# Optimization experiments

Measured on AMD Instinct MI355X. Metric: run time of the kernel, lower is better.

Reference implementation:

```python
"""Hybrid decoder trunk: two chunked gMLP spatial-gating layers followed by two
sliding-window GQA layers with attention sinks that share one YOCO-style K/V.

Input  x: (BATCH, SEQ, D_MODEL) float32
Output  : (BATCH, SEQ, D_MODEL) float32
"""
import math
import jax, jax.numpy as jnp
from jax import lax
import numpy as np

D_MODEL = 2048
BATCH = 4
SEQ = 2048
DEPTH = 4

N_A_LAYERS = DEPTH // 2
N_B_LAYERS = DEPTH - N_A_LAYERS
CHUNK = 128
A_GROUPS = 8
A_HALF = D_MODEL
HEAD_DIM = 64
N_HEADS = D_MODEL // HEAD_DIM
N_KV_HEADS = N_HEADS // 8
WINDOW = 128
BLOCK = WINDOW
N_BUCKETS = 32
MAX_DISTANCE = 128
D_FF = ((8 * D_MODEL // 3 + 255) // 256) * 256
RMS_EPS = 1e-5
NEG_INF = -1e30


def rmsnorm(x, g):
    x32 = x.astype(jnp.float32)
    y = x32 * lax.rsqrt(jnp.mean(x32 * x32, axis=-1, keepdims=True) + RMS_EPS)
    return (y * g.astype(jnp.float32)).astype(x.dtype)


def swiglu(x, w_gate, w_up, w_down):
    return (jax.nn.silu(x @ w_gate) * (x @ w_up)) @ w_down


def gmlp_mixer(xn, w_in, norm_v, w_s, b_s, w_out):
    """Chunked causal spatial gating: out = (u * (tril(W_s) v + b)) W_out."""
    B, S, _ = xn.shape
    n_chunks = S // CHUNK
    z = jax.nn.gelu(xn @ w_in)
    u, v = jnp.split(z, 2, axis=-1)
    v = rmsnorm(v, norm_v)
    v = v.reshape(B, n_chunks, CHUNK, A_GROUPS, A_HALF // A_GROUPS)
    w_causal = jnp.tril(w_s)
    s = jnp.einsum('gts,bcsgd->bctgd', w_causal, v) + b_s.T[None, None, :, :, None]
    gated = u * s.reshape(B, S, A_HALF)
    return gated @ w_out


def t5_bucket(dist):
    """Causal T5 bucketing of non-negative distances q - k."""
    max_exact = N_BUCKETS // 2
    is_small = dist < max_exact
    d = jnp.maximum(dist, 1).astype(jnp.float32)
    large = max_exact + (jnp.log(d / max_exact) / math.log(MAX_DISTANCE / max_exact)
                         * (N_BUCKETS - max_exact)).astype(jnp.int32)
    large = jnp.minimum(large, N_BUCKETS - 1)
    return jnp.where(is_small, dist, large)


def banded_sink_attention(q, k, v, sinks, rel_bias):
    """Sliding-window GQA in banded blocks with per-head sink logits and T5 bias.
    q: (B, S, N_HEADS, HEAD_DIM); k, v: (B, S, N_KV_HEADS, HEAD_DIM)."""
    B, S = q.shape[0], q.shape[1]
    nb = S // BLOCK
    grp = N_HEADS // N_KV_HEADS
    qb = q.reshape(B, nb, BLOCK, N_KV_HEADS, grp, HEAD_DIM).astype(jnp.float32)

    def band(t):
        tp = jnp.pad(t, ((0, 0), (BLOCK, 0), (0, 0), (0, 0)))
        prev = tp[:, :S].reshape(B, nb, BLOCK, N_KV_HEADS, HEAD_DIM)
        cur = t.reshape(B, nb, BLOCK, N_KV_HEADS, HEAD_DIM)
        return jnp.concatenate([prev, cur], axis=2)

    kb = band(k).astype(jnp.float32)
    vb = band(v)
    scores = jnp.einsum('bcqhgd,bckhd->bchgqk', qb, kb) / math.sqrt(HEAD_DIM)

    dist = np.arange(BLOCK)[:, None] + BLOCK - np.arange(2 * BLOCK)[None, :]
    in_window = (dist >= 0) & (dist < WINDOW)
    bucket = t5_bucket(jnp.asarray(np.clip(dist, 0, None), dtype=jnp.int32))
    bias = rel_bias[bucket].astype(jnp.float32)
    bias = bias.transpose(2, 0, 1).reshape(N_KV_HEADS, grp, BLOCK, 2 * BLOCK)
    key_exists = (np.arange(nb)[:, None] * BLOCK - BLOCK + np.arange(2 * BLOCK)[None, :]) >= 0
    mask = in_window[None] & key_exists[:, None, :]
    mask = jnp.asarray(mask)[None, :, None, None]
    scores = jnp.where(mask, scores + bias, NEG_INF)

    sink = sinks.astype(jnp.float32).reshape(N_KV_HEADS, grp)[None, None, :, :, None, None]
    m = jnp.maximum(scores.max(axis=-1, keepdims=True), sink)
    p = jnp.exp(scores - m)
    denom = p.sum(axis=-1, keepdims=True) + jnp.exp(sink - m)
    probs = (p / denom).astype(v.dtype)
    out = jnp.einsum('bchgqk,bckhd->bcqhgd', probs, vb)
    return out.reshape(B, S, N_HEADS * HEAD_DIM)


def setup_inputs(seed: int = 0) -> dict:
    key = jax.random.key(seed)
    ks = jax.random.split(key, 24)
    f32 = jnp.float32
    out_scale = (2.0 * DEPTH) ** -0.5

    def nrm(k, shape, scale):
        return jax.random.normal(k, shape, f32) * scale

    kv_dim = 2 * N_KV_HEADS * HEAD_DIM
    return {
        "x": nrm(ks[0], (BATCH, SEQ, D_MODEL), 1.0),
        "mix_norm": 1.0 + nrm(ks[1], (DEPTH, D_MODEL), 0.1),
        "ffn_norm": 1.0 + nrm(ks[2], (DEPTH, D_MODEL), 0.1),
        "a_w_in": nrm(ks[3], (N_A_LAYERS, D_MODEL, 2 * A_HALF), D_MODEL ** -0.5),
        "a_norm_v": 1.0 + nrm(ks[4], (N_A_LAYERS, A_HALF), 0.1),
        "a_w_s": nrm(ks[5], (N_A_LAYERS, A_GROUPS, CHUNK, CHUNK), CHUNK ** -0.5),
        "a_b_s": 1.0 + nrm(ks[6], (N_A_LAYERS, A_GROUPS, CHUNK), 0.1),
        "a_w_out": nrm(ks[7], (N_A_LAYERS, A_HALF, D_MODEL), A_HALF ** -0.5 * out_scale),
        "kv_norm": 1.0 + nrm(ks[8], (D_MODEL,), 0.1),
        "w_kv": nrm(ks[9], (D_MODEL, kv_dim), D_MODEL ** -0.5),
        "b_kv": nrm(ks[10], (kv_dim,), 0.02),
        "b_w_q": nrm(ks[11], (N_B_LAYERS, D_MODEL, N_HEADS * HEAD_DIM), D_MODEL ** -0.5),
        "b_b_q": nrm(ks[12], (N_B_LAYERS, N_HEADS * HEAD_DIM), 0.02),
        "b_sinks": nrm(ks[13], (N_B_LAYERS, N_HEADS), 1.0),
        "b_w_o": nrm(ks[14], (N_B_LAYERS, N_HEADS * HEAD_DIM, D_MODEL), (N_HEADS * HEAD_DIM) ** -0.5 * out_scale),
        "b_b_o": nrm(ks[15], (N_B_LAYERS, D_MODEL), 0.02),
        "rel_bias": nrm(ks[16], (N_BUCKETS, N_HEADS), 0.5),
        "ffn_w_gate": nrm(ks[17], (DEPTH, D_MODEL, D_FF), D_MODEL ** -0.5),
        "ffn_w_up": nrm(ks[18], (DEPTH, D_MODEL, D_FF), D_MODEL ** -0.5),
        "ffn_w_down": nrm(ks[19], (DEPTH, D_FF, D_MODEL), D_FF ** -0.5 * out_scale),
        "final_norm": 1.0 + nrm(ks[20], (D_MODEL,), 0.1),
    }


def reference(x, mix_norm, ffn_norm, a_w_in, a_norm_v, a_w_s, a_b_s, a_w_out,
              kv_norm, w_kv, b_kv, b_w_q, b_b_q, b_sinks, b_w_o, b_b_o, rel_bias,
              ffn_w_gate, ffn_w_up, ffn_w_down, final_norm):
    B, S, _ = x.shape
    h = x
    k_shared = None
    v_shared = None
    for layer in range(DEPTH):
        xn = rmsnorm(h, mix_norm[layer])
        if layer < N_A_LAYERS:
            i = layer
            h = h + gmlp_mixer(xn, a_w_in[i], a_norm_v[i], a_w_s[i], a_b_s[i], a_w_out[i])
        else:
            i = layer - N_A_LAYERS
            q = (xn @ b_w_q[i] + b_b_q[i]).reshape(B, S, N_HEADS, HEAD_DIM)
            attn = banded_sink_attention(q, k_shared, v_shared, b_sinks[i], rel_bias)
            h = h + attn @ b_w_o[i] + b_b_o[i]
        h = h + swiglu(rmsnorm(h, ffn_norm[layer]), ffn_w_gate[layer], ffn_w_up[layer], ffn_w_down[layer])
        if layer == N_A_LAYERS - 1:
            kv = rmsnorm(h, kv_norm) @ w_kv + b_kv
            k_flat, v_flat = jnp.split(kv, 2, axis=-1)
            k_shared = k_flat.reshape(B, S, N_KV_HEADS, HEAD_DIM)
            v_shared = v_flat.reshape(B, S, N_KV_HEADS, HEAD_DIM)
    return rmsnorm(h, final_norm)
```

## Files before the change

### kernel.hip

```cpp
#include <hip/hip_runtime.h>
#include <hip/hip_cooperative_groups.h>
#include <cstdio>
#include <cstdint>
namespace cg = cooperative_groups;
#ifndef MK_COOP
#define MK_COOP 1
#endif
#ifndef MK_SPLIT
#define MK_SPLIT 0
#endif
#ifndef MK_LAZY
#define MK_LAZY 1
#endif
#ifndef MK_RESID
#define MK_RESID 1
#endif
__device__ __forceinline__ int opaque_tid() { int t = threadIdx.x; asm volatile("" : "+v"(t)); return t; }
#ifndef MK_F16
#define MK_F16 0
#endif
typedef _Float16 h16x2_t __attribute__((ext_vector_type(2)));
typedef _Float16 h16x8_t __attribute__((ext_vector_type(8)));
typedef short s16x8_t __attribute__((ext_vector_type(8)));
typedef float f32x4_t __attribute__((ext_vector_type(4)));
__device__ __forceinline__ unsigned pkh16(float lo, float hi) { unsigned r; asm volatile("v_cvt_pk_f16_f32 %0, %1, %2" : "=v"(r) : "v"(lo), "v"(hi)); return r; }
__device__ __forceinline__ float unpkh_lo(unsigned w) { return (float)__builtin_bit_cast(h16x2_t, w)[0]; }
__device__ __forceinline__ float unpkh_hi(unsigned w) { return (float)__builtin_bit_cast(h16x2_t, w)[1]; }
#if MK_F16
__device__ __forceinline__ unsigned pk16(float lo, float hi) { unsigned r; asm volatile("v_cvt_pk_f16_f32 %0, %1, %2" : "=v"(r) : "v"(lo), "v"(hi)); return r; }
__device__ __forceinline__ float unpk_lo(unsigned w) { return (float)__builtin_bit_cast(h16x2_t, w)[0]; }
__device__ __forceinline__ float unpk_hi(unsigned w) { return (float)__builtin_bit_cast(h16x2_t, w)[1]; }
__device__ __forceinline__ f32x4_t mfma16(s16x8_t a, s16x8_t b, f32x4_t c, int, int, int) { return __builtin_amdgcn_mfma_f32_16x16x32_f16(__builtin_bit_cast(h16x8_t, a), __builtin_bit_cast(h16x8_t, b), c, 0, 0, 0); }
#else
__device__ __forceinline__ unsigned pk16(float lo, float hi) { unsigned r; asm volatile("v_cvt_pk_bf16_f32 %0, %1, %2" : "=v"(r) : "v"(lo), "v"(hi)); return r; }
__device__ __forceinline__ float unpk_lo(unsigned w) { return __uint_as_float(w << 16); }
__device__ __forceinline__ float unpk_hi(unsigned w) { return __uint_as_float(w & 0xffff0000u); }
__device__ __forceinline__ f32x4_t mfma16(s16x8_t a, s16x8_t b, f32x4_t c, int, int, int) { return __builtin_amdgcn_mfma_f32_16x16x32_bf16(a, b, c, 0, 0, 0); }
#endif
namespace pg8 {
#define PG8_LAS __attribute__((address_space(3)))
typedef unsigned short bf16_t;
typedef short bf16x8 __attribute__((ext_vector_type(8)));
typedef float f32x4 __attribute__((ext_vector_type(4)));
typedef unsigned u32x4 __attribute__((ext_vector_type(4)));
constexpr int BM = 256, BK = 64, HALF = 128, HTB = HALF * BK * 2  , STAGE_BYTES = 8 * HTB, NXCD = 8, WGM = 4;

__host__ __device__ __forceinline__ int lds_byte(int r, int c) { const int st = (r >> 4) * 2 + (c >> 5), rr = r & 15, cc = c & 31, ob = rr * 64 + cc * 2; return st * 1024 + (ob ^ (((ob >> 9) & 1) << 5)); }
__host__ __device__ __forceinline__ void stage_rc(int b, int& R, int& C) { const int st = b / 1024, sb = b % 1024, swz = sb ^ (((sb >> 9) & 1) << 5); R = (st >> 1) * 16 + swz / 64; C = (st & 1) * 32 + (swz % 64) / 2; }
__host__ __device__ __forceinline__ int perm32(int rho) { const int n = rho >> 4, i = rho & 15; return 8 * (i >> 2) + 4 * n + (i & 3); }

struct Unit { int pm, pn, kp, slot; };
struct Gemm { const bf16_t* A; const bf16_t* Bt; int M, N, K, nt; };

struct StaticOrder {
    int nM, nN, nwg, G, c, limit;
    __host__ __device__ void init(int M, int N, int G_, int c_) { nM = M / BM; nN = N / BM; nwg = nM * nN; G = G_; c = c_; limit = nwg; }
    __host__ __device__ void map(int L, Unit& u) const {
        int wgid = L; { const int q = nwg / NXCD, r = nwg % NXCD, xcd = wgid % NXCD, off = wgid / NXCD; wgid = (xcd < r ? xcd * (q + 1) : r * (q + 1) + (xcd - r) * q) + off; }
        const int nig = WGM * nN, gid = wgid / nig, fm = gid * WGM, gsz = (nM - fm) < WGM ? (nM - fm) : WGM;
        u.pm = fm + ((wgid % nig) % gsz); u.pn = (wgid % nig) / gsz; u.kp = 0; u.slot = 0;
    }
    __host__ __device__ bool next(int i, Unit& u) const {
        const long L = (long)i * G + c; if (L >= limit) return false;
        map((int)L, u); u.slot = i; return true;
    }
// ... 388 lines not shown
            }
        }
        if constexpr (ALIGN_EPI) { if (wr == 0) PG8_BAR; }
        if constexpr (!Epi::AFTER_DRAIN) { E(acc, cur, wr, wc, fr, fq); S.done(cur); }
        if (!has_next) break;
#pragma unroll
        for (int a = 0; a < 2; ++a)
#pragma unroll
            for (int b = 0; b < 2; ++b)
#pragma unroll
                for (int m = 0; m < 4; ++m)
#pragma unroll
                    for (int n = 0; n < 2; ++n) acc[a][b][m][n] = (f32x4){0.f, 0.f, 0.f, 0.f};
        cur = nxt; cA = nA; cB = nB; ++ui;
        if constexpr (ALIGN_EPI) { if (wr == 1) PG8_BAR; }
    }
    PG8_WAIT_V(0);
    if constexpr (!ALIGN_EPI) { if (wr == 0) PG8_BAR; }
    PG8_BAR;
    if constexpr (Epi::AFTER_DRAIN) { E.fused(acc, cur, wr, wc, fr, fq, lds, wid, lane); S.done(cur); }
#undef PG8_SA
#undef PG8_SB
#undef PG8_STAGE
#undef PG8_LDA
#undef PG8_LDB
#undef PG8_MMA
#undef PG8_WAIT_V
#undef PG8_WAIT_L
#undef PG8_BAR
#undef PG8_SCHED
}
}

constexpr int M = 8192, DM = 2048, SEQ = 2048, DFF = 5632, NH = 32, NKV = 4, HD = 64;
constexpr int NWAVES = 8, NTHREADS = 512;
constexpr size_t MiB = 1u << 20;
constexpr size_t WS_HSTAT = 1 * MiB, WS_VSTAT = 2 * MiB;
constexpr size_t WS_AIN = 4 * MiB;
constexpr size_t WS_AOUT = 36 * MiB;
constexpr size_t WS_FUP = 52 * MiB;
constexpr size_t WS_FDN = 228 * MiB;
constexpr size_t WS_Q0 = 316 * MiB;
constexpr size_t WS_Q1 = 326 * MiB;
constexpr size_t WS_WO = 334 * MiB;
constexpr size_t WS_HB = 350 * MiB;
constexpr size_t WS_B1 = 382 * MiB;
constexpr size_t WS_B2 = 414 * MiB;
constexpr size_t WS_B3 = 446 * MiB;
constexpr size_t WS_ACT = 478 * MiB;
constexpr size_t WS_KV = 566 * MiB;
constexpr size_t WS_LO = 638 * MiB;
constexpr size_t WS_XB = 574 * MiB;
constexpr size_t WS_END = 670 * MiB;
constexpr size_t CTL_FLAGS = 32768;
constexpr int LDS_BYTES = 147456;
constexpr int N_PHASES = 22;
constexpr int TAB_OFF = 131072;
constexpr int MISC_OFF = 140 * 1024;
constexpr size_t CTL_ZERO_BYTES = 65536;

#define LAS __attribute__((address_space(3)))
#define KAS __attribute__((address_space(4)))
typedef const float* cfp;
typedef const KAS cfp* kin_t;
typedef unsigned short bf16;
typedef unsigned v4u __attribute__((ext_vector_type(4)));
typedef unsigned v2u __attribute__((ext_vector_type(2)));
typedef float f32x4 __attribute__((ext_vector_type(4)));
typedef short bf16x8 __attribute__((ext_vector_type(8)));
#define LDS_WAIT() asm volatile("s_waitcnt lgkmcnt(0)" ::: "memory")
__device__ __forceinline__ unsigned pk2(float lo, float hi) { return pg8::cvt_pk_bf16(lo, hi); }
__device__ __forceinline__ float bf2f(unsigned short b) { return __uint_as_float((unsigned)b << 16); }
__device__ __forceinline__ float wave_sum(float v) {
#pragma unroll
    for (int o = 1; o < 64; o <<= 1) v += __shfl_xor(v, o);
    return v;
}

#define XB_TMO      128
#define XB_XCNT(j)  (256  + 64 * (j))
#define XB_XSUB(j)  (1280 + 64 * (j))
#define XB_XGEN(j)  (2304 + 64 * (j))
#define XB_TOP      3328
#define XB_TOPGEN   3392
#define XCD_BAR_WORDS 3456
#define XB_SPIN_CAP (1u << 18)

__device__ __forceinline__ unsigned xb_ld(unsigned* p)              { return __hip_atomic_load(p, __ATOMIC_RELAXED, __HIP_MEMORY_SCOPE_AGENT); }
__device__ __forceinline__ unsigned xb_add(unsigned* p, unsigned v) { return __hip_atomic_fetch_add(p, v, __ATOMIC_RELAXED, __HIP_MEMORY_SCOPE_AGENT); }
__device__ __forceinline__ unsigned xb_xcc_id() { return (unsigned)__builtin_amdgcn_s_getreg((3 << 11) | 20) & 0xFu; }
#define XB_SPIN(cond, bar) do { unsigned _sp = 0; while (cond) { __builtin_amdgcn_s_sleep(1); \
    if ((++_sp & 255u) == 0u) { if (xb_ld(&(bar)[XB_TMO])) break; if (_sp > XB_SPIN_CAP) { atomicAdd(&(bar)[XB_TMO], 1u); break; } } } } while (0)

struct XcdBarrier {
    unsigned* bar; unsigned x;
    volatile LAS unsigned* st;
};

__device__ __forceinline__ XcdBarrier xcd_barrier_post(unsigned* bar, volatile LAS unsigned* st) {
    XcdBarrier b; b.bar = bar; b.x = xb_xcc_id(); b.st = st;
    if (threadIdx.x == 0) (void)xb_add(&bar[XB_XCNT(b.x)], 1u);
    return b;
}
__device__ __forceinline__ void xcd_barrier_complete(unsigned* bar, unsigned x, unsigned& nloc, unsigned& nx) {
    const unsigned G = gridDim.x * gridDim.y * gridDim.z;
    unsigned sum, cnt, mine, sp = 0u;
    for (;;) {
        sum = 0u; cnt = 0u; mine = 0u;
#pragma unroll
        for (unsigned j = 0; j < 16; ++j) { const unsigned c = xb_ld(&bar[XB_XCNT(j)]); sum += c; cnt += (c > 0u) ? 1u : 0u; mine = (j == x) ? c : mine; }
        if (sum == G) break;
        __builtin_amdgcn_s_sleep(1);
        if ((++sp & 255u) == 0u) { if (xb_ld(&bar[XB_TMO])) break; if (sp > XB_SPIN_CAP) { atomicAdd(&bar[XB_TMO], 1u); break; } }
    }
    nloc = mine > 0u ? mine : 1u; nx = cnt > 0u ? cnt : 1u;
}

__device__ __forceinline__ void xcd_barrier(const XcdBarrier& b) {
    asm volatile("s_waitcnt vmcnt(0)" ::: "memory");
    __syncthreads();
    if (threadIdx.x == 0) {
        unsigned* bar = b.bar;
        __builtin_amdgcn_s_waitcnt(0);
        unsigned nloc = b.st[0], nx = b.st[1];
        if (nloc == 0u) { xcd_barrier_complete(bar, b.x, nloc, nx); b.st[0] = nloc; b.st[1] = nx; }
        const unsigned old = xb_add(&bar[XB_XSUB(b.x)], 1u);
        const unsigned gen = old / nloc;
        if (old + 1u == (gen + 1u) * nloc) {
            __builtin_amdgcn_fence(__ATOMIC_RELEASE, "agent");
            asm volatile("s_waitcnt vmcnt(0)" ::: "memory");
            const unsigned og = xb_add(&bar[XB_TOP], 1u);
            const unsigned tg = og / nx;
            if (og + 1u == (tg + 1u) * nx) xb_add(&bar[XB_TOPGEN], 1u);
            else XB_SPIN(xb_ld(&bar[XB_TOPGEN]) == tg, bar);
            __builtin_amdgcn_fence(__ATOMIC_ACQUIRE, "agent");
            xb_add(&bar[XB_XGEN(b.x)], 1u);
            asm volatile("s_waitcnt vmcnt(0)" ::: "memory");
        } else {
            XB_SPIN(xb_ld(&bar[XB_XGEN(b.x)]) == gen, bar);
            __builtin_amdgcn_fence(__ATOMIC_ACQUIRE, "agent");
            asm volatile("s_waitcnt vmcnt(0)" ::: "memory");
        }
    }
    __syncthreads();
}

__device__ __forceinline__ void tr_item(const float* W, int K, int N, bf16* WT, int k0, int n0, int drow0, const float* gain, LAS float* scr, int lane) {
    const int lr = lane >> 4, lc = 4 * (lane & 15);
    f32x4 wv[16];
#pragma unroll
    for (int i = 0; i < 16; ++i) wv[i] = *(const f32x4*)(W + (size_t)(k0 + 4 * i + lr) * N + n0 + lc);
#pragma unroll
    for (int i = 0; i < 16; ++i) { LAS float* d = scr + (4 * i + lr) * 65 + lc; d[0] = wv[i][0]; d[1] = wv[i][1]; d[2] = wv[i][2]; d[3] = wv[i][3]; }
    LDS_WAIT();
    const int c = lane & 7;
    f32x4 g0 = {1.f, 1.f, 1.f, 1.f}, g1 = {1.f, 1.f, 1.f, 1.f};
    if (gain) { g0 = *(const f32x4*)(gain + k0 + 8 * c); g1 = *(const f32x4*)(gain + k0 + 8 * c + 4); }
#pragma unroll
    for (int j = 0; j < 8; ++j) {
        const int n = (lane >> 3) + 8 * j; const LAS float* s = scr + (8 * c) * 65 + n;
        v4u o; o.x = pk2(s[0 * 65] * g0[0], s[1 * 65] * g0[1]); o.y = pk2(s[2 * 65] * g0[2], s[3 * 65] * g0[3]);
        o.z = pk2(s[4 * 65] * g1[0], s[5 * 65] * g1[1]); o.w = pk2(s[6 * 65] * g1[2], s[7 * 65] * g1[3]);
        *(v4u*)(WT + (size_t)(drow0 + n) * K + k0 + 8 * c) = o;
    }
    LDS_WAIT();
}
__device__ __forceinline__ void tr_mat(const float* W, int K, int N, bf16* WT, int item, const float* gain, int mode  , LAS float* scr, int lane) {
    const int nblk = N >> 6; const int kb = item / nblk, nb = item - kb * nblk; const int n0 = nb * 64;
    int drow0 = n0;
    if (mode) drow0 = (n0 >> 7) * 256 + (n0 & 127) + (mode == 2 ? 128 : 0);
    tr_item(W, K, N, WT, kb * 64, n0, drow0, gain, scr, lane);
}

__device__ __forceinline__ int mat_items(int id) { return id < 2 ? 32 * 64 : id < 4 ? 32 * 32 : id < 16 ? 32 * 88 : id == 16 ? 32 * 8 : 32 * 32; }
__device__ __forceinline__ void convert_item(int id, int r, kin_t in, unsigned char* ws, LAS float* scr, int lane) {
    const float* mixn = in[1]; const float* ffnn = in[2];
    if (id < 2) tr_mat(in[3] + (size_t)id * DM * 4096, DM, 4096, (bf16*)(ws + WS_AIN + (size_t)id * 16 * MiB), r, mixn + id * DM, 0, scr, lane);
    else if (id < 4) tr_mat(in[7] + (size_t)(id - 2) * DM * DM, DM, DM, (bf16*)(ws + WS_AOUT + (size_t)(id - 2) * 8 * MiB), r, nullptr, 0, scr, lane);
    else if (id < 8) tr_mat(in[17] + (size_t)(id - 4) * DM * DFF, DM, DFF, (bf16*)(ws + WS_FUP + (size_t)(id - 4) * 44 * MiB), r, ffnn + (id - 4) * DM, 1, scr, lane);
    else if (id < 12) tr_mat(in[18] + (size_t)(id - 8) * DM * DFF, DM, DFF, (bf16*)(ws + WS_FUP + (size_t)(id - 8) * 44 * MiB), r, ffnn + (id - 8) * DM, 2, scr, lane);
    else if (id < 16) tr_mat(in[19] + (size_t)(id - 12) * DFF * DM, DFF, DM, (bf16*)(ws + WS_FDN + (size_t)(id - 12) * 22 * MiB), r, nullptr, 0, scr, lane);
    else if (id == 16) tr_mat(in[9], DM, 512, (bf16*)(ws + WS_Q0) + (size_t)2048 * DM, r, in[8], 0, scr, lane);
    else if (id < 19) tr_mat(in[11] + (size_t)(id - 17) * DM * DM, DM, DM, (bf16*)(ws + (id == 18 ? WS_Q1 : WS_Q0)), r, mixn + (2 + id - 17) * DM, 0, scr, lane);
    else tr_mat(in[14] + (size_t)(id - 19) * DM * DM, DM, DM, (bf16*)(ws + WS_WO + (size_t)(id - 19) * 8 * MiB), r, nullptr, 0, scr, lane);
}
__device__ __forceinline__ void convert_set(LAS unsigned char* lds, kin_t in, unsigned char* ws, unsigned long long set, int widx, int nworkers) {
    const int tid = opaque_tid(), lane = tid & 63, wave = __builtin_amdgcn_readfirstlane(tid >> 6);
    LAS float* scr = (LAS float*)(lds + wave * 16640);
    int base = 0;
    for (; (set & 31ull) != 31ull; set >>= 5) {
        const int id = (int)(set & 31ull), n = mat_items(id);
        int start = (widx - base) % nworkers; if (start < 0) start += nworkers;
        for (int r = start; r < n; r += nworkers) convert_item(id, r, in, ws, scr, lane);
        base += n;
    }
}
#define MSET1(a) ((unsigned long long)(a) | (31ull << 5))
#define MSET3(a, b, c) ((unsigned long long)(a) | ((unsigned long long)(b) << 5) | ((unsigned long long)(c) << 10) | (31ull << 15))
#define MSET4(a, b, c, d) ((unsigned long long)(a) | ((unsigned long long)(b) << 5) | ((unsigned long long)(c) << 10) | ((unsigned long long)(d) << 15) | (31ull << 20))
#define MSET7(a, b, c, d, e, f, g) ((unsigned long long)(a) | ((unsigned long long)(b) << 5) | ((unsigned long long)(c) << 10) | ((unsigned long long)(d) << 15) | ((unsigned long long)(e) << 20) | ((unsigned long long)(f) << 25) | ((unsigned long long)(g) << 30) | (31ull << 35))
#if MK_LAZY
#define MSET5(a, b, c, d, e) ((unsigned long long)(a) | ((unsigned long long)(b) << 5) | ((unsigned long long)(c) << 10) | ((unsigned long long)(d) << 15) | ((unsigned long long)(e) << 20) | (31ull << 25))
constexpr unsigned long long SET_PRO = MSET4(0, 2, 4, 8);
constexpr unsigned long long SET_PH4 = MSET5(12, 1, 3, 9, 5), SET_PH9 = MSET4(13, 17, 16, 19), SET_PH11 = MSET3(6, 10, 7), SET_PH14 = MSET4(14, 18, 20, 11), SET_PH19 = MSET1(15);
#endif
__device__ __forceinline__ void tail_convert(LAS unsigned char* lds, kin_t in, unsigned char* ws, unsigned long long set, int nunits, int blk, int nblk) {
    const int nfull = nunits % nblk;
    if (blk < nfull) return;
    const int wave = __builtin_amdgcn_readfirstlane(threadIdx.x >> 6);
    convert_set(lds, in, ws, set, (blk - nfull) * NWAVES + wave, (nblk - nfull) * NWAVES);
}

__device__ __forceinline__ void prologue_phase(LAS unsigned char* lds, kin_t in, float* H, unsigned char* ws, int blk, int nblk) {
    const int tid = opaque_tid(), lane = tid & 63, wave = __builtin_amdgcn_readfirstlane(tid >> 6);
    const int gw = blk * NWAVES + wave, NGW = nblk * NWAVES;
#if MK_LAZY
    convert_set(lds, in, ws, SET_PRO, gw, NGW);
#else
    for (int id = 0; id < 21; ++id) convert_set(lds, in, ws, MSET1(id), gw, NGW);
#endif
    const float* x = in[0]; bf16* HB = (bf16*)(ws + WS_HB); float* hstats = (float*)(ws + WS_HSTAT);
    for (int m = gw; m < M; m += NGW) {
        const f32x4* xr = (const f32x4*)(x + (size_t)m * DM) + lane;
        v2u* hb = (v2u*)(HB + (size_t)m * DM) + lane;
        f32x4 v[8]; float s = 0.f;
#pragma unroll
        for (int j = 0; j < 8; ++j) { v[j] = xr[64 * j]; s += (v[j][0] * v[j][0] + v[j][1] * v[j][1]) + (v[j][2] * v[j][2] + v[j][3] * v[j][3]); }
        const float tot = wave_sum(s);
#pragma unroll
        for (int j = 0; j < 8; ++j) { v2u o; o.x = pk2(v[j][0], v[j][1]); o.y = pk2(v[j][2], v[j][3]); hb[64 * j] = o;
            if (MK_RESID == 3) { v2u l; l.x = pkh16(v[j][0], v[j][1]); l.y = pkh16(v[j][2], v[j][3]); ((v2u*)((bf16*)(ws + WS_LO) + (size_t)m * DM))[lane + 64 * j] = l; }
            if (MK_RESID == 2) { v2u l; l.x = pk2(v[j][0] - unpk_lo(o.x), v[j][1] - unpk_hi(o.x)); l.y = pk2(v[j][2] - unpk_lo(o.y), v[j][3] - unpk_hi(o.y)); ((v2u*)((bf16*)(ws + WS_LO) + (size_t)m * DM))[lane + 64 * j] = l; } }
        if (lane < 32) hstats[(size_t)m * 32 + lane] = (lane == 0) ? tot : 0.f;
    }
}

__device__ __forceinline__ void final_phase(float* H, const bf16* HB, const bf16* LO, const float* hstats, const float* fn, int blk, int nblk) {
    const int tid = opaque_tid(), lane = tid & 63, wave = tid >> 6;
    const int gw = blk * NWAVES + wave, NGW = nblk * NWAVES;
    if (MK_RESID == 0) {
        f32x4 g[8];
#pragma unroll
        for (int j = 0; j < 8; ++j) g[j] = ((const f32x4*)fn)[lane + 64 * j];
        for (int m = gw; m < M; m += NGW) {
            const float p = (lane < 32) ? hstats[(size_t)m * 32 + lane] : 0.f;
            const float rstd = rsqrtf(wave_sum(p) * (1.0f / 2048.0f) + 1e-5f);
            f32x4* hr = (f32x4*)(H + (size_t)m * DM) + lane;
#pragma unroll
            for (int j = 0; j < 8; ++j) { f32x4 v = hr[64 * j]; v = v * rstd * g[j]; hr[64 * j] = v; }
        }
    } else {
        f32x4 g[4][2];
#pragma unroll
        for (int j = 0; j < 4; ++j) { g[j][0] = ((const f32x4*)fn)[2 * (lane + 64 * j)]; g[j][1] = ((const f32x4*)fn)[2 * (lane + 64 * j) + 1]; }
        for (int m = gw; m < M; m += NGW) {
            v4u hb[4], lo[4];
#pragma unroll
            for (int j = 0; j < 4; ++j) { hb[j] = ((const v4u*)((MK_RESID == 3 ? LO : HB) + (size_t)m * DM))[lane + 64 * j]; if (MK_RESID == 2) lo[j] = ((const v4u*)(LO + (size_t)m * DM))[lane + 64 * j]; }
            const float p = (lane < 32) ? hstats[(size_t)m * 32 + lane] : 0.f;
            const float rstd = rsqrtf(wave_sum(p) * (1.0f / 2048.0f) + 1e-5f);
            f32x4* orow = (f32x4*)(H + (size_t)m * DM);
#pragma unroll
            for (int j = 0; j < 4; ++j) {
                f32x4 a, b; if (MK_RESID == 3) pg8::h8_to_f32(hb[j], a, b); else pg8::bf8_to_f32(hb[j], a, b);
                if (MK_RESID == 2) { f32x4 c, d; pg8::bf8_to_f32(lo[j], c, d); a = a + c; b = b + d; }
                orow[2 * (lane + 64 * j)] = a * rstd * g[j][0]; orow[2 * (lane + 64 * j) + 1] = b * rstd * g[j][1];
            }
        }
    }
}

constexpr int G_RV = 0, G_WC = 1024, G_WCP = 272, G_VT = 36864, G_VTP = 528;
__device__ __forceinline__ void gate_phase(LAS unsigned char* lds, const bf16* U, const bf16* V, bf16* G, const float* vstats, const float* Ws, const float* bs, const float* gnorm, int blk, int nblk) {
    const int tid = opaque_tid(), lane = tid & 63, wid = __builtin_amdgcn_readfirstlane(tid >> 6), l15 = lane & 15, fq = lane >> 4;
    LAS float* RV = (LAS float*)(lds + G_RV);
    for (int unit = blk; unit < 512; unit += nblk) {
        const int chunk = unit >> 3, g = unit & 7, R0 = chunk * 128;
        const int srow = tid >> 2, sq = tid & 3;
        const f32x4* sp = (const f32x4*)(vstats + (size_t)(R0 + srow) * 32 + sq * 8);
        const f32x4 sa = sp[0], sb = sp[1];
        v4u val[8]; f32x4 wsv[8]; v2u uu[8][2]; f32x4 gn[2]; float bb[8];
#pragma unroll
        for (int i = 0; i < 8; ++i) { const int idx = i * NTHREADS + tid, s_ = idx >> 5, dc = (idx & 31) * 8; val[i] = *(const v4u*)(V + (size_t)(R0 + s_) * DM + g * 256 + dc); }
#pragma unroll
        for (int i = 0; i < 8; ++i) { const int idx = i * NTHREADS + tid, t = idx >> 5, s4 = (idx & 31) * 4; wsv[i] = *(const f32x4*)(Ws + (size_t)(g * 128 + t) * 128 + s4); }
#pragma unroll
        for (int nt = 0; nt < 2; ++nt) {
            const int col = g * 256 + 32 * wid + 16 * nt + 4 * fq;
            gn[nt] = *(const f32x4*)(gnorm + col);
#pragma unroll
            for (int mt = 0; mt < 8; ++mt) uu[mt][nt] = *(const v2u*)(U + (size_t)(R0 + 16 * mt + l15) * DM + col);
        }
#pragma unroll
        for (int mt = 0; mt < 8; ++mt) bb[mt] = bs[g * 128 + 16 * mt + l15];
        {
            float s_ = ((sa[0] + sa[1]) + (sa[2] + sa[3])) + ((sb[0] + sb[1]) + (sb[2] + sb[3]));
            s_ += __shfl_xor(s_, 1); s_ += __shfl_xor(s_, 2);
            if (sq == 0) RV[srow] = rsqrtf(s_ * (1.0f / 2048.0f) + 1e-5f);
        }
#pragma unroll
        for (int i = 0; i < 8; ++i) { const int idx = i * NTHREADS + tid, s_ = idx >> 5, dc = (idx & 31) * 8; *(LAS v4u*)(lds + G_VT + s_ * G_VTP + dc * 2) = val[i]; }
        __syncthreads();
#pragma unroll
        for (int i = 0; i < 8; ++i) {
            const int idx = i * NTHREADS + tid, t = idx >> 5, s4 = (idx & 31) * 4;
            f32x4 w = wsv[i];
            const f32x4 r = *(const LAS f32x4*)(RV + s4);
#pragma unroll
            for (int e = 0; e < 4; ++e) w[e] = (s4 + e <= t) ? w[e] * r[e] : 0.f;
            v2u o; o.x = pk2(w[0], w[1]); o.y = pk2(w[2], w[3]);
            *(LAS v2u*)(lds + G_WC + t * G_WCP + s4 * 2) = o;
        }
        __syncthreads();
        f32x4 acc[8][2];
#pragma unroll
        for (int mt = 0; mt < 8; ++mt) { acc[mt][0] = (f32x4){0.f, 0.f, 0.f, 0.f}; acc[mt][1] = (f32x4){0.f, 0.f, 0.f, 0.f}; }
#pragma unroll
        for (int ks = 0; ks < 4; ++ks) {
            bf16x8 vf[2];
#pragma unroll
            for (int nt = 0; nt < 2; ++nt)
#pragma unroll
                for (int j = 0; j < 8; ++j)
                    vf[nt][j] = (short)*(const LAS unsigned short*)(lds + G_VT + (32 * ks + 8 * fq + j) * G_VTP + (32 * wid + 16 * nt + l15) * 2);
#pragma unroll
            for (int mt = 0; mt < 8; ++mt) {
                if (2 * ks < mt + 1) {
                    const bf16x8 wf = *(const LAS bf16x8*)(lds + G_WC + (16 * mt + l15) * G_WCP + (32 * ks + 8 * fq) * 2);
                    acc[mt][0] = mfma16(vf[0], wf, acc[mt][0], 0, 0, 0);
                    acc[mt][1] = mfma16(vf[1], wf, acc[mt][1], 0, 0, 0);
                }
            }
        }
#pragma unroll
        for (int nt = 0; nt < 2; ++nt) {
            const int col = g * 256 + 32 * wid + 16 * nt + 4 * fq;
#pragma unroll
            for (int mt = 0; mt < 8; ++mt) {
                const int t = 16 * mt + l15; const float b = bb[mt];
                const v2u u2 = uu[mt][nt];
                const float u0 = unpk_lo(u2.x), u1 = unpk_hi(u2.x), u2f = unpk_lo(u2.y), u3 = unpk_hi(u2.y);
                const f32x4 a = acc[mt][nt];
                v2u o; o.x = pk2(u0 * (gn[nt][0] * a[0] + b), u1 * (gn[nt][1] * a[1] + b)); o.y = pk2(u2f * (gn[nt][2] * a[2] + b), u3 * (gn[nt][3] * a[3] + b));
                *(v2u*)(G + (size_t)(R0 + t) * DM + col) = o;
            }
        }
        __syncthreads();
    }
}

constexpr int A_KS = 0, A_KSP = 144, A_VT = 36864, A_VTP = 528, A_LUT = 70656;
__device__ __forceinline__ void attn_phase(LAS unsigned char* lds, const bf16* Q, const bf16* KV, bf16* O, const float* sinks, const float* rel_bias, int blk, int nblk) {
    const int tid = opaque_tid(), lane = tid & 63, wid = __builtin_amdgcn_readfirstlane(tid >> 6), l15 = lane & 15, fq = lane >> 4;
    LAS float* LUT = (LAS float*)(lds + A_LUT);
    constexpr float LOG2E = 1.4426950408889634f;
    for (int unit = blk; unit < 256; unit += nblk) {
        const int hk = unit & 3, c = (unit >> 2) & 15, b = unit >> 6;
        const int rowq0 = b * SEQ + c * 128, rowk0 = rowq0 - 128;
        v4u kva[4], vva[4];
#pragma unroll
        for (int i = 0; i < 4; ++i) {
            const int idx = i * NTHREADS + tid, kk = idx >> 3, c8 = idx & 7;
            const bool ok = (c > 0) || (kk >= 128);
            kva[i] = (v4u){0u, 0u, 0u, 0u}; vva[i] = (v4u){0u, 0u, 0u, 0u};
            if (ok) { const bf16* p = KV + (size_t)(rowk0 + kk) * 512 + hk * 64 + c8 * 8; kva[i] = *(const v4u*)p; vva[i] = *(const v4u*)(p + 256); }
        }
#pragma unroll
        for (int i = 0; i < 4; ++i) {
            const int idx = i * NTHREADS + tid, kk = idx >> 3, c8 = idx & 7;
            const v4u kv = kva[i], vv = vva[i];
            *(LAS v4u*)(lds + A_KS + kk * A_KSP + c8 * 16) = kv;
            const int kp = (kk & ~31) + ((kk >> 2) & 3) * 8 + ((kk >> 4) & 1) * 4 + (kk & 3);
            LAS unsigned short* vt = (LAS unsigned short*)(lds + A_VT + (c8 * 8) * A_VTP + kp * 2);
            vt[0 * (A_VTP / 2)] = (unsigned short)(vv.x & 0xffffu); vt[1 * (A_VTP / 2)] = (unsigned short)(vv.x >> 16);
            vt[2 * (A_VTP / 2)] = (unsigned short)(vv.y & 0xffffu); vt[3 * (A_VTP / 2)] = (unsigned short)(vv.y >> 16);
            vt[4 * (A_VTP / 2)] = (unsigned short)(vv.z & 0xffffu); vt[5 * (A_VTP / 2)] = (unsigned short)(vv.z >> 16);
            vt[6 * (A_VTP / 2)] = (unsigned short)(vv.w & 0xffffu); vt[7 * (A_VTP / 2)] = (unsigned short)(vv.w >> 16);
        }
#pragma unroll
        for (int i = 0; i < 3; ++i) {
            const int idx = i * NTHREADS + tid, hh = idx / 192, dist = idx - hh * 192 - 32;
            float val = -1e30f;
            if (dist >= 0 && dist < 128) {
                int bucket = dist;
                if (dist >= 16) { bucket = 16 + (int)(__log2f((float)dist * 0.0625f) * (16.0f / 3.0f)); bucket = bucket > 31 ? 31 : bucket; }
                val = rel_bias[bucket * NH + hk * 8 + hh] * LOG2E;
            }
            LUT[idx] = val;
        }
        __syncthreads();
        const int h = hk * 8 + wid; const float sink = sinks[h] * LOG2E;
        const LAS float* lutb = LUT + wid * 192 + 32 + l15 + 128 - 4 * fq;
        const bf16* qbase = Q + (size_t)(rowq0 + l15) * DM + h * 64 + 8 * fq;
        bf16x8 qall[8][2];
#pragma unroll
        for (int t = 0; t < 8; ++t) { qall[t][0] = *(const bf16x8*)(qbase + (size_t)(16 * t) * DM); qall[t][1] = *(const bf16x8*)(qbase + (size_t)(16 * t) * DM + 32); }
#pragma unroll
        for (int qp = 0; qp < 4; ++qp) {
            const int kt0 = 2 * qp;
            bf16x8 qf[2][2];
#pragma unroll
            for (int t = 0; t < 2; ++t) { qf[t][0] = qall[2 * qp + t][0]; qf[t][1] = qall[2 * qp + t][1]; }
            f32x4 acc[2][10];
            const LAS unsigned char* kb = lds + A_KS + (16 * kt0 + l15) * A_KSP + 16 * fq;
#pragma unroll
            for (int r = 0; r < 10; ++r) {
                const LAS unsigned char* kp = kb + r * 16 * A_KSP;
                const bf16x8 k0 = *(const LAS bf16x8*)kp, k1 = *(const LAS bf16x8*)(kp + 64);
#pragma unroll
// ... 17 lines not shown
                    const float pen = ((c == 0) && (kt0 + r < 8)) ? -1e30f : 0.f;
#pragma unroll
                    for (int j = 0; j < 4; ++j) {
                        const float sc = acc[t][r][j] + (lb[r][j] + pen);
                        acc[t][r][j] = sc; mx = fmaxf(mx, sc);
                    }
                }
                mx = fmaxf(mx, __shfl_xor(mx, 16)); mx = fmaxf(mx, __shfl_xor(mx, 32)); mx = fmaxf(mx, sink);
                float sum = 0.f;
#pragma unroll
                for (int r = 0; r < 10; ++r)
#pragma unroll
                    for (int j = 0; j < 4; ++j) { const float pe = __builtin_amdgcn_exp2f(acc[t][r][j] - mx); acc[t][r][j] = pe; sum += pe; }
                sum += __shfl_xor(sum, 16); sum += __shfl_xor(sum, 32);
                sum += __builtin_amdgcn_exp2f(sink - mx);
                inv[t] = 1.0f / sum;
            }
            f32x4 o[2][4];
#pragma unroll
            for (int t = 0; t < 2; ++t)
#pragma unroll
                for (int dt = 0; dt < 4; ++dt) o[t][dt] = (f32x4){0.f, 0.f, 0.f, 0.f};
            const LAS unsigned char* vb = lds + A_VT + l15 * A_VTP + (32 * qp + 8 * fq) * 2;
#pragma unroll
            for (int cs = 0; cs < 5; ++cs) {
                bf16x8 pf[2];
#pragma unroll
                for (int t = 0; t < 2; ++t) {
                    v4u pw; pw.x = pk2(acc[t][2 * cs][0], acc[t][2 * cs][1]); pw.y = pk2(acc[t][2 * cs][2], acc[t][2 * cs][3]); pw.z = pk2(acc[t][2 * cs + 1][0], acc[t][2 * cs + 1][1]); pw.w = pk2(acc[t][2 * cs + 1][2], acc[t][2 * cs + 1][3]);
                    pf[t] = __builtin_bit_cast(bf16x8, pw);
                }
#pragma unroll
                for (int dt = 0; dt < 4; ++dt) {
                    const bf16x8 vf = *(const LAS bf16x8*)(vb + (16 * dt) * A_VTP + cs * 64);
                    o[0][dt] = mfma16(vf, pf[0], o[0][dt], 0, 0, 0);
                    o[1][dt] = mfma16(vf, pf[1], o[1][dt], 0, 0, 0);
                }
            }
#pragma unroll
            for (int t = 0; t < 2; ++t) {
                bf16* op = O + (size_t)(rowq0 + 16 * (2 * qp + t) + l15) * DM + h * 64 + 4 * fq;
#pragma unroll
                for (int dt = 0; dt < 4; ++dt) { v2u w; w.x = pk2(o[t][dt][0] * inv[t], o[t][dt][1] * inv[t]); w.y = pk2(o[t][dt][2] * inv[t], o[t][dt][3] * inv[t]); *(v2u*)(op + 16 * dt) = w; }
            }
        }
        __syncthreads();
    }
}

struct Args { const float* in[21]; float* out; unsigned char* ws; int ph_lo, ph_hi; };
__global__ void __launch_bounds__(NTHREADS, 2) mk_fwd(Args a_unused) {
    extern __shared__ __attribute__((aligned(16))) unsigned char lds_raw[];
    LAS unsigned char* lds = (LAS unsigned char*)lds_raw;
    const int blk = blockIdx.x, nblk = gridDim.x;
    const KAS Args* ap = (const KAS Args*)__builtin_amdgcn_kernarg_segment_ptr();
    const int ph_hi = ap->ph_hi;
#if MK_COOP
    volatile LAS unsigned* MISC = (volatile LAS unsigned*)(lds + MISC_OFF);
    if (threadIdx.x < 2) MISC[threadIdx.x] = 0u;
    __syncthreads();
    XcdBarrier bar = xcd_barrier_post((unsigned*)ap->ws, MISC);
#endif
    for (int ph = ap->ph_lo; ph < ph_hi; ++ph) {
        const KAS Args* p = ap; asm volatile("" : "+s"(p));
        unsigned char* ws = p->ws;
        float* H = p->out; bf16* HB = (bf16*)(ws + WS_HB);
        float* hstats = (float*)(ws + WS_HSTAT); float* vstats = (float*)(ws + WS_VSTAT);
        bf16* B1 = (bf16*)(ws + WS_B1); bf16* B2 = (bf16*)(ws + WS_B2); bf16* B3 = (bf16*)(ws + WS_B3);
        bf16* ACT = (bf16*)(ws + WS_ACT); bf16* KVB = (bf16*)(ws + WS_KV);
        float* xbuf = (float*)(ws + WS_XB); unsigned* sflags = (unsigned*)(ws + CTL_FLAGS);
        const bool split_ok = MK_SPLIT && (nblk == 256);
        int nrep = 1;
#ifdef MK_PROBE
        { const int sub_ = (ph - 1) % 5; const bool mid = ph > 0 && ph < N_PHASES - 1;
          if ((MK_PROBE & 1) && ph == 0) nrep = 2;
          if ((MK_PROBE & 2) && mid && sub_ == 1) nrep = 2;
          if ((MK_PROBE & 4) && mid && sub_ == 3) nrep = 2;
          if ((MK_PROBE & 8) && mid && sub_ == 0) nrep = 2; }
#endif
        for (int rep = 0; rep < nrep; ++rep) {
        if (ph == 0) prologue_phase(lds, p->in, H, ws, blk, nblk);
        else if (ph == N_PHASES - 1) final_phase(H, HB, (const bf16*)(ws + WS_LO), hstats, p->in[20], blk, nblk);
        else {
            const int L = (ph - 1) / 5, sub = (ph - 1) % 5, i = L - 2;
            if (sub == 0) {
                if (L < 2) {
                    pg8::Gemm g{HB, (const bf16*)(ws + WS_AIN + (size_t)L * 16 * MiB), M, 4096, DM, DM / 64}; pg8::StaticOrder S; S.init(M, 4096, nblk, blk);
                    PG8_LAS float* tab = (PG8_LAS float*)(lds + TAB_OFF); pg8::build_ms_table(tab, hstats, S);
                    pg8::EpiGeluUV E{B1, B2, hstats, vstats, tab};
                    pg8::gemm_phase<pg8::EpiGeluUV, pg8::StaticOrder, true, true>(lds, g, S, E);
                } else {
                    const bool split = split_ok && (i == 0);
                    const int N = (i == 0 && !split) ? 2560 : 2048;
                    pg8::Gemm g{HB, (const bf16*)(ws + (i ? WS_Q1 : WS_Q0)), M, N, DM, DM / 64}; pg8::StaticOrder S; S.init(M, N, nblk, blk);
#if MK_LAZY
                    if (i == 0) { tail_convert(lds, p->in, ws, SET_PH11, split ? 256 : 320, blk, nblk); __syncthreads(); }
#endif
                    PG8_LAS float* tab = split ? (PG8_LAS float*)nullptr : (PG8_LAS float*)(lds + TAB_OFF); if (!split) pg8::build_ms_table(tab, hstats, S);
                    pg8::EpiQKV E{B1, KVB, hstats, p->in[12] + i * DM, p->in[10], 0.125f * 1.4426950408889634f, tab};
                    pg8::Unit su; pg8::SplitOrder S2{S, 0, 4, 64, 1, blk}; bool has_split = false;
                    if (split) {
                        has_split = S2.next(0, su);
                        pg8::Gemm g2{HB, (const bf16*)(ws + WS_Q0), M, 2560, DM, 8};
                        pg8::EpiStore E2{xbuf, sflags + 4 * 128, 4};
                        pg8::gemm_phase<pg8::EpiStore, pg8::SplitOrder, false, true>(lds, g2, S2, E2);
                    }
                    pg8::gemm_phase<pg8::EpiQKV, pg8::StaticOrder, true, true>(lds, g, S, E);
                    if (has_split) pg8::split_fixup(E, xbuf, sflags + 4 * 128, 4, su);
                }
            } else if (sub == 1) {
                if (L < 2) gate_phase(lds, B1, B2, B3, vstats, p->in[5] + (size_t)L * 8 * 128 * 128, p->in[6] + L * 8 * 128, p->in[4] + L * DM, blk, nblk);
                else attn_phase(lds, B1, KVB, B2, p->in[13] + i * NH, p->in[16], blk, nblk);
            } else if (sub == 3) {
                pg8::Gemm g{HB, (const bf16*)(ws + WS_FUP + (size_t)L * 44 * MiB), M, 2 * DFF, DM, DM / 64}; pg8::StaticOrder S; S.init(M, 2 * DFF, nblk, blk);
                if (split_ok) S.limit = 1280;
#if MK_LAZY
                tail_convert(lds, p->in, ws, L == 0 ? SET_PH4 : L == 1 ? SET_PH9 : L == 2 ? SET_PH14 : SET_PH19, split_ok ? 256 : 1408, blk, nblk);
                __syncthreads();
#endif
                PG8_LAS float* tab = split_ok ? (PG8_LAS float*)nullptr : (PG8_LAS float*)(lds + TAB_OFF); if (!split_ok) pg8::build_ms_table(tab, hstats, S);
                pg8::EpiSwiglu E{ACT, hstats, tab};
                pg8::Unit su; pg8::SplitOrder S2{S, 1280, 2, 128, 0, blk}; bool has_split = false;
                if (split_ok) {
                    has_split = S2.next(0, su);
                    pg8::Gemm g2{HB, (const bf16*)(ws + WS_FUP + (size_t)L * 44 * MiB), M, 2 * DFF, DM, 16};
                    pg8::EpiStore E2{xbuf, sflags + L * 128, 2};
                    pg8::gemm_phase<pg8::EpiStore, pg8::SplitOrder, false, true>(lds, g2, S2, E2);
                }
                pg8::gemm_phase<pg8::EpiSwiglu, pg8::StaticOrder, true, true>(lds, g, S, E);
                if (has_split) pg8::split_fixup(E, xbuf, sflags + L * 128, 2, su);
            } else {
                const bf16* A; const bf16* Bt; int K; const float* bias = nullptr;
                if (sub == 2) { K = DM; if (L < 2) { A = B3; Bt = (const bf16*)(ws + WS_AOUT + (size_t)L * 8 * MiB); } else { A = B2; Bt = (const bf16*)(ws + WS_WO + (size_t)i * 8 * MiB); bias = p->in[15] + i * DM; } }
                else { K = DFF; A = ACT; Bt = (const bf16*)(ws + WS_FDN + (size_t)L * 22 * MiB); }
                pg8::Gemm g{A, Bt, M, DM, K, K / 64}; pg8::StaticOrder S; S.init(M, DM, nblk, blk);
                pg8::EpiResid E{H, HB, hstats, bias, (ph == 3) ? p->in[0] : (MK_RESID == 0 ? (const float*)H : (const float*)nullptr), (bf16*)(ws + WS_LO)};
                pg8::gemm_phase<pg8::EpiResid, pg8::StaticOrder, true, true>(lds, g, S, E);
            }
        }
        }
        if (ph + 1 < ph_hi) {
#if MK_COOP
            if (ph_hi > 1000) cg::this_grid().sync();
            xcd_barrier(bar);
#endif
        }
    }
}

extern "C" void kernel_launch(void* const* d_in, const int* in_sizes, int n_in, void* d_out, int out_size, void* d_ws, size_t ws_size, hipStream_t stream) {
    static int grid = 0;
    if (grid == 0) {
        if (n_in != 21 || out_size != M * DM || ws_size < WS_END) { fprintf(stderr, "kernel_launch: unexpected shapes (n_in %d out %d ws %zu)\n", n_in, out_size, ws_size); grid = -1; return; }
        int dev = 0, cus = 0, per_cu = 0;
        hipGetDevice(&dev); hipDeviceGetAttribute(&cus, hipDeviceAttributeMultiprocessorCount, dev);
        hipFuncSetAttribute((const void*)mk_fwd, hipFuncAttributeMaxDynamicSharedMemorySize, LDS_BYTES);
        if (hipOccupancyMaxActiveBlocksPerMultiprocessor(&per_cu, (const void*)mk_fwd, NTHREADS, LDS_BYTES) != hipSuccess || per_cu < 1) per_cu = 1;
        (void)hipGetLastError();
        grid = cus * per_cu;
        if (grid <= 0) grid = 256;
    }
    if (grid < 0) return;
    Args a{};
    for (int i = 0; i < 21; ++i) a.in[i] = (const float*)d_in[i];
    a.out = (float*)d_out; a.ws = (unsigned char*)d_ws;
#if MK_COOP
    if (hipMemsetAsync(d_ws, 0, CTL_ZERO_BYTES, stream) != hipSuccess) { fprintf(stderr, "kernel_launch: memset failed\n"); return; }
    a.ph_lo = 0; a.ph_hi = N_PHASES;
    void* args[] = {&a};
    hipError_t e = hipLaunchCooperativeKernel((const void*)mk_fwd, dim3(grid), dim3(NTHREADS), args, LDS_BYTES, stream);
    if (e != hipSuccess) fprintf(stderr, "cooperative launch failed: %s (grid %d)\n", hipGetErrorString(e), grid);
#else
    for (int ph = 0; ph < N_PHASES; ++ph) {
        a.ph_lo = ph; a.ph_hi = ph + 1;
        hipLaunchKernelGGL(mk_fwd, dim3(grid), dim3(NTHREADS), LDS_BYTES, stream, a);
    }
#endif
}
```

Baseline: 2.773 ms.

## Remap blocks per XCD so dependent phases sync with XCD-local barriers

At startup the blocks take a census of their XCD ids. When the grid is exactly 256 blocks spread 32 per XCD over 8 XCDs, each block gets a logical index that is its rank within its XCD times 8 plus the XCD index. The gate, attention and final phases then give each XCD its own contiguous range of rows or units, so the producer-consumer handoffs between most phases stay inside one XCD. Those phase boundaries use a cheaper XCD-local barrier, and the grid-wide barrier is kept only at phases with cross-XCD dependencies. This aims to cut global barrier latency and cross-XCD cache traffic, but correctness depends on the hard-coded phase list and on the GEMM tile ownership matching the remapped block index.

```diff
diff --git a/kernel.hip b/kernel.hip
--- a/kernel.hip
+++ b/kernel.hip
@@ -11,6 +11,9 @@
 #endif
 #ifndef MK_LAZY
 #define MK_LAZY 1
+#endif
+#ifndef MK_XLOCAL
+#define MK_XLOCAL 1
 #endif
 #ifndef MK_RESID
 #define MK_RESID 1
@@ -505,6 +508,7 @@
 constexpr size_t WS_LO = 638 * MiB;
 constexpr size_t WS_XB = 574 * MiB;
 constexpr size_t WS_END = 670 * MiB;
+constexpr size_t CTL_CENSUS = 49152;
 constexpr size_t CTL_FLAGS = 32768;
 constexpr int LDS_BYTES = 147456;
 constexpr int N_PHASES = 22;
@@ -598,6 +602,24 @@
     __syncthreads();
 }
 
+__device__ __forceinline__ void xcd_barrier_local(const XcdBarrier& b) {
+    asm volatile("s_waitcnt vmcnt(0)" ::: "memory");
+    __syncthreads();
+    if (threadIdx.x == 0) {
+        unsigned* bar = b.bar;
+        __builtin_amdgcn_s_waitcnt(0);
+        unsigned nloc = b.st[0], nx = b.st[1];
+        if (nloc == 0u) { xcd_barrier_complete(bar, b.x, nloc, nx); b.st[0] = nloc; b.st[1] = nx; }
+        const unsigned old = xb_add(&bar[XB_XSUB(b.x)], 1u);
+        const unsigned gen = old / nloc;
+        if (old + 1u == (gen + 1u) * nloc) xb_add(&bar[XB_XGEN(b.x)], 1u);
+        else XB_SPIN(xb_ld(&bar[XB_XGEN(b.x)]) == gen, bar);
+        __builtin_amdgcn_fence(__ATOMIC_ACQUIRE, "agent");
+        asm volatile("s_waitcnt vmcnt(0)" ::: "memory");
+    }
+    __syncthreads();
+}
+
 __device__ __forceinline__ void tr_item(const float* W, int K, int N, bf16* WT, int k0, int n0, int drow0, const float* gain, LAS float* scr, int lane) {
     const int lr = lane >> 4, lc = 4 * (lane & 15);
     f32x4 wv[16];
@@ -688,14 +710,14 @@
     }
 }
 
-__device__ __forceinline__ void final_phase(float* H, const bf16* HB, const bf16* LO, const float* hstats, const float* fn, int blk, int nblk) {
+__device__ __forceinline__ void final_phase(float* H, const bf16* HB, const bf16* LO, const float* hstats, const float* fn, int blk, int nblk, int nmax) {
     const int tid = opaque_tid(), lane = tid & 63, wave = tid >> 6;
     const int gw = blk * NWAVES + wave, NGW = nblk * NWAVES;
     if (MK_RESID == 0) {
         f32x4 g[8];
 #pragma unroll
         for (int j = 0; j < 8; ++j) g[j] = ((const f32x4*)fn)[lane + 64 * j];
-        for (int m = gw; m < M; m += NGW) {
+        for (int m = gw, it_ = 0; m < M && it_ < nmax; m += NGW, ++it_) {
             const float p = (lane < 32) ? hstats[(size_t)m * 32 + lane] : 0.f;
             const float rstd = rsqrtf(wave_sum(p) * (1.0f / 2048.0f) + 1e-5f);
             f32x4* hr = (f32x4*)(H + (size_t)m * DM) + lane;
@@ -706,7 +728,7 @@
         f32x4 g[4][2];
 #pragma unroll
         for (int j = 0; j < 4; ++j) { g[j][0] = ((const f32x4*)fn)[2 * (lane + 64 * j)]; g[j][1] = ((const f32x4*)fn)[2 * (lane + 64 * j) + 1]; }
-        for (int m = gw; m < M; m += NGW) {
+        for (int m = gw, it_ = 0; m < M && it_ < nmax; m += NGW, ++it_) {
             v4u hb[4], lo[4];
 #pragma unroll
             for (int j = 0; j < 4; ++j) { hb[j] = ((const v4u*)((MK_RESID == 3 ? LO : HB) + (size_t)m * DM))[lane + 64 * j]; if (MK_RESID == 2) lo[j] = ((const v4u*)(LO + (size_t)m * DM))[lane + 64 * j]; }
@@ -724,10 +746,10 @@
 }
 
 constexpr int G_RV = 0, G_WC = 1024, G_WCP = 272, G_VT = 36864, G_VTP = 528;
-__device__ __forceinline__ void gate_phase(LAS unsigned char* lds, const bf16* U, const bf16* V, bf16* G, const float* vstats, const float* Ws, const float* bs, const float* gnorm, int blk, int nblk) {
+__device__ __forceinline__ void gate_phase(LAS unsigned char* lds, const bf16* U, const bf16* V, bf16* G, const float* vstats, const float* Ws, const float* bs, const float* gnorm, int blk, int nblk, int nmax) {
     const int tid = opaque_tid(), lane = tid & 63, wid = __builtin_amdgcn_readfirstlane(tid >> 6), l15 = lane & 15, fq = lane >> 4;
     LAS float* RV = (LAS float*)(lds + G_RV);
-    for (int unit = blk; unit < 512; unit += nblk) {
+    for (int unit = blk, it_ = 0; unit < 512 && it_ < nmax; unit += nblk, ++it_) {
         const int chunk = unit >> 3, g = unit & 7, R0 = chunk * 128;
         const int srow = tid >> 2, sq = tid & 3;
         const f32x4* sp = (const f32x4*)(vstats + (size_t)(R0 + srow) * 32 + sq * 8);
@@ -803,11 +825,11 @@
 }
 
 constexpr int A_KS = 0, A_KSP = 144, A_VT = 36864, A_VTP = 528, A_LUT = 70656;
-__device__ __forceinline__ void attn_phase(LAS unsigned char* lds, const bf16* Q, const bf16* KV, bf16* O, const float* sinks, const float* rel_bias, int blk, int nblk) {
+__device__ __forceinline__ void attn_phase(LAS unsigned char* lds, const bf16* Q, const bf16* KV, bf16* O, const float* sinks, const float* rel_bias, int blk, int nblk, int nmax) {
     const int tid = opaque_tid(), lane = tid & 63, wid = __builtin_amdgcn_readfirstlane(tid >> 6), l15 = lane & 15, fq = lane >> 4;
     LAS float* LUT = (LAS float*)(lds + A_LUT);
     constexpr float LOG2E = 1.4426950408889634f;
-    for (int unit = blk; unit < 256; unit += nblk) {
+    for (int unit = blk, it_ = 0; unit < 256 && it_ < nmax; unit += nblk, ++it_) {
         const int hk = unit & 3, c = (unit >> 2) & 15, b = unit >> 6;
         const int rowq0 = b * SEQ + c * 128, rowk0 = rowq0 - 128;
         v4u kva[4], vva[4];
@@ -931,7 +953,7 @@
 __global__ void __launch_bounds__(NTHREADS, 2) mk_fwd(Args a_unused) {
     extern __shared__ __attribute__((aligned(16))) unsigned char lds_raw[];
     LAS unsigned char* lds = (LAS unsigned char*)lds_raw;
-    const int blk = blockIdx.x, nblk = gridDim.x;
+    int blk = blockIdx.x; const int nblk = gridDim.x; bool xl = false;
     const KAS Args* ap = (const KAS Args*)__builtin_amdgcn_kernarg_segment_ptr();
     const int ph_hi = ap->ph_hi;
 #if MK_COOP
@@ -939,6 +961,29 @@
     if (threadIdx.x < 2) MISC[threadIdx.x] = 0u;
     __syncthreads();
     XcdBarrier bar = xcd_barrier_post((unsigned*)ap->ws, MISC);
+#if MK_XLOCAL
+    if (threadIdx.x == 0) {
+        typedef __attribute__((address_space(1))) unsigned gu32_;
+        gu32_* cen = (gu32_*)((unsigned*)(ap->ws + CTL_CENSUS));
+        const unsigned x = xb_xcc_id();
+        const unsigned rank = __hip_atomic_fetch_add(cen + 64 * x, 1u, __ATOMIC_RELAXED, __HIP_MEMORY_SCOPE_AGENT);
+        unsigned cnt[16], sp = 0; bool done = false;
+        while (!done) {
+            unsigned sum = 0;
+#pragma unroll
+            for (int j = 0; j < 16; ++j) { cnt[j] = __hip_atomic_load(cen + 64 * j, __ATOMIC_RELAXED, __HIP_MEMORY_SCOPE_AGENT); sum += cnt[j]; }
+            done = (sum == (unsigned)nblk);
+            if (!done) { __builtin_amdgcn_s_sleep(1); if (++sp > (1u << 20)) break; }
+        }
+        bool ok = done && (nblk == 256); unsigned npop = 0, xidx = 0;
+#pragma unroll
+        for (int j = 0; j < 16; ++j) { if (cnt[j]) { ++npop; if (cnt[j] != 32u) ok = false; if ((unsigned)j < x) ++xidx; } }
+        ok = ok && (npop == 8);
+        MISC[2] = ok ? rank * 8u + xidx : (unsigned)blockIdx.x; MISC[3] = ok ? 1u : 0u;
+    }
+    __syncthreads();
+    blk = __builtin_amdgcn_readfirstlane((int)MISC[2]); xl = __builtin_amdgcn_readfirstlane((int)MISC[3]) != 0;
+#endif
 #endif
     for (int ph = ap->ph_lo; ph < ph_hi; ++ph) {
         const KAS Args* p = ap; asm volatile("" : "+s"(p));
@@ -959,7 +1004,7 @@
 #endif
         for (int rep = 0; rep < nrep; ++rep) {
         if (ph == 0) prologue_phase(lds, p->in, H, ws, blk, nblk);
-        else if (ph == N_PHASES - 1) final_phase(H, HB, (const bf16*)(ws + WS_LO), hstats, p->in[20], blk, nblk);
+        else if (ph == N_PHASES - 1) final_phase(H, HB, (const bf16*)(ws + WS_LO), hstats, p->in[20], xl ? 128 * (blk & 7) + (blk >> 3) : blk, xl ? 32 : nblk, xl ? 4 : (1 << 30));
         else {
             const int L = (ph - 1) / 5, sub = (ph - 1) % 5, i = L - 2;
             if (sub == 0) {
@@ -988,8 +1033,8 @@
                     if (has_split) pg8::split_fixup(E, xbuf, sflags + 4 * 128, 4, su);
                 }
             } else if (sub == 1) {
-                if (L < 2) gate_phase(lds, B1, B2, B3, vstats, p->in[5] + (size_t)L * 8 * 128 * 128, p->in[6] + L * 8 * 128, p->in[4] + L * DM, blk, nblk);
-                else attn_phase(lds, B1, KVB, B2, p->in[13] + i * NH, p->in[16], blk, nblk);
+                if (L < 2) gate_phase(lds, B1, B2, B3, vstats, p->in[5] + (size_t)L * 8 * 128 * 128, p->in[6] + L * 8 * 128, p->in[4] + L * DM, xl ? 64 * (blk & 7) + (blk >> 3) : blk, xl ? 32 : nblk, xl ? 2 : (1 << 30));
+                else attn_phase(lds, B1, KVB, B2, p->in[13] + i * NH, p->in[16], xl ? 32 * (blk & 7) + (blk >> 3) : blk, xl ? 32 : nblk, xl ? 1 : (1 << 30));
             } else if (sub == 3) {
                 pg8::Gemm g{HB, (const bf16*)(ws + WS_FUP + (size_t)L * 44 * MiB), M, 2 * DFF, DM, DM / 64}; pg8::StaticOrder S; S.init(M, 2 * DFF, nblk, blk);
                 if (split_ok) S.limit = 1280;
@@ -1021,7 +1066,7 @@
         if (ph + 1 < ph_hi) {
 #if MK_COOP
             if (ph_hi > 1000) cg::this_grid().sync();
-            xcd_barrier(bar);
+            if (xl && !(ph == 0 || ph == 4 || ph == 9 || ph == 11 || ph == 14 || ph == 19)) xcd_barrier_local(bar); else xcd_barrier(bar);
 #endif
         }
     }
```

New measurement: 2.705 ms (median of 2 runs). 1.03x faster.
